# Performance work log

Measured on AMD Instinct MI355X. Metric: run time of the kernel, lower is better.

The kernel has to match this reference:

```python
import math
import jax, jax.numpy as jnp
from jax import lax
import numpy as np

D_MODEL = 1024
BATCH = 4
SEQ = 4096
DEPTH = 2

HEAD_DIM = 64
BRANCH_WIDTH = D_MODEL // 2
N_BRANCHES = 4
Q_BLOCK = 128
FOX_HEADS = BRANCH_WIDTH // HEAD_DIM
LRU_BLOCKS = 8
LRU_BLOCK_DIM = BRANCH_WIDTH // LRU_BLOCKS
CONV_WIDTH = 4
LRU_C = 8.0
NSA_HEADS = BRANCH_WIDTH // HEAD_DIM
NSA_KV_HEADS = 2
NSA_GROUP = NSA_HEADS // NSA_KV_HEADS
NSA_KV_WIDTH = NSA_KV_HEADS * HEAD_DIM
CMP_BLOCK = 32
CMP_STRIDE = 16
CMP_HIDDEN = 2 * HEAD_DIM
SLC_BLOCK = 64
SLC_TOPK = 16
SLC_LOCAL = 2
SLC_FORCE_SCORE = 1e6
WINDOW = 512
SG_CHUNK = 128
SG_GROUPS = 8
SG_GROUP_DIM = BRANCH_WIDTH // SG_GROUPS

NORM_EPS = 1e-6
NEG_INF = -1e30


def _in_split_sizes():
    W = BRANCH_WIDTH
    return (W, W, W, FOX_HEADS, W,
            W, W,
            W, NSA_KV_WIDTH, NSA_KV_WIDTH, NSA_KV_WIDTH,
            NSA_KV_WIDTH, NSA_KV_WIDTH, NSA_KV_WIDTH,
            3 * NSA_HEADS, W,
            W, W, W,
            N_BRANCHES * D_MODEL)


def rms_norm(x, g):
    x32 = x.astype(jnp.float32)
    y = x32 * lax.rsqrt(jnp.mean(x32 * x32, axis=-1, keepdims=True) + NORM_EPS)
    return (y * g.astype(jnp.float32)).astype(x.dtype)


def layer_norm(x, g):
    x32 = x.astype(jnp.float32)
    mu = jnp.mean(x32, axis=-1, keepdims=True)
    xc = x32 - mu
    y = xc * lax.rsqrt(jnp.mean(xc * xc, axis=-1, keepdims=True) + NORM_EPS)
    return (y * g.astype(jnp.float32)).astype(x.dtype)


def masked_softmax(s, mask):
    p = jax.nn.softmax(jnp.where(mask, s, NEG_INF), axis=-1)
    return jnp.where(mask, p, 0.0)


def fox_attention(q, k, v, f_logit):
    B, S, H, dh = q.shape
    n_blk = S // Q_BLOCK
    scale = 1.0 / math.sqrt(dh)
    c = jnp.cumsum(jax.nn.log_sigmoid(f_logit.astype(jnp.float32)), axis=1)
    c_k = c.transpose(0, 2, 1)[:, :, None, :]
    qb = q.reshape(B, n_blk, Q_BLOCK, H, dh).transpose(1, 0, 2, 3, 4)
    cb = c.reshape(B, n_blk, Q_BLOCK, H).transpose(1, 0, 2, 3)
    pos_k = jnp.arange(S)

    def block(args):
        q_i, c_i, i = args
        t = i * Q_BLOCK + jnp.arange(Q_BLOCK)
        s = jnp.einsum('bqhd,bkhd->bhqk', q_i, k).astype(jnp.float32) * scale
        s = s + c_i.transpose(0, 2, 1)[..., None] - c_k
        p = masked_softmax(s, pos_k[None, :] <= t[:, None])
        return jnp.einsum('bhqk,bkhd->bqhd', p.astype(v.dtype), v)

    out = lax.map(block, (qb, cb, jnp.arange(n_blk)))
    return out.transpose(1, 0, 2, 3, 4).reshape(B, S, H, dh)


def rg_lru(xb, conv_w, conv_b, w_a, b_a, w_x, b_x, lam):
    B, S, W = xb.shape
    xc = lax.conv_general_dilated(
        xb, conv_w.reshape(CONV_WIDTH, 1, W).astype(xb.dtype), window_strides=(1,),
        padding=[(CONV_WIDTH - 1, 0)], dimension_numbers=('NWC', 'WIO', 'NWC'),
        feature_group_count=W) + conv_b
    xh = xc.reshape(B, S, LRU_BLOCKS, LRU_BLOCK_DIM)
    r = jax.nn.sigmoid((jnp.einsum('bsnd,nde->bsne', xh, w_a).reshape(B, S, W) + b_a).astype(jnp.float32))
    i_g = jax.nn.sigmoid((jnp.einsum('bsnd,nde->bsne', xh, w_x).reshape(B, S, W) + b_x).astype(jnp.float32))
    log_a = -LRU_C * r * jax.nn.softplus(-lam.astype(jnp.float32))
    a = jnp.exp(log_a)
    b = jnp.sqrt(-jnp.expm1(2.0 * log_a)) * (i_g * xc.astype(jnp.float32))

    def combine(left, right):
        a_l, b_l = left
        a_r, b_r = right
        return a_l * a_r, a_r * b_l + b_r

    _, h = lax.associative_scan(combine, (a, b), axis=1)
    return h.astype(xb.dtype)


def _cmp_slc_overlap(n_cmp, n_slc):
    c0 = np.arange(n_cmp) * CMP_STRIDE
    s0 = np.arange(n_slc) * SLC_BLOCK
    ov = np.minimum(c0[:, None] + CMP_BLOCK, s0[None, :] + SLC_BLOCK) - np.maximum(c0[:, None], s0[None, :])
    return (np.clip(ov, 0, None) / CMP_BLOCK).astype(np.float32)


def nsa_attention(q, k_cmp, v_cmp, k_slc, v_slc, k_win, v_win, gates,
                  kn_g, cmp_pos, wk1, wk2, wv1, wv2):
    B, S, H, dh = q.shape
    G, R = NSA_KV_HEADS, NSA_GROUP
    scale = 1.0 / math.sqrt(dh)
    n_cmp = (S - CMP_BLOCK) // CMP_STRIDE + 1
    blk_idx = np.arange(n_cmp)[:, None] * CMP_STRIDE + np.arange(CMP_BLOCK)[None, :]
    cmp_end = jnp.asarray(blk_idx[:, -1])

    def compress(t, w1, w2):
        tb = t[:, blk_idx] + cmp_pos[None, None, :, None, :]
        tb = tb.transpose(0, 1, 3, 2, 4).reshape(B, n_cmp, G, CMP_BLOCK * dh)
        return jax.nn.silu(tb @ w1) @ w2

    k_c = rms_norm(compress(k_cmp, wk1, wk2), kn_g)
    v_c = compress(v_cmp, wv1, wv2)
    n_slc = S // SLC_BLOCK
    top_k = min(SLC_TOPK, n_slc)
    overlap = jnp.asarray(_cmp_slc_overlap(n_cmp, n_slc))
    ks_blk = rms_norm(k_slc, kn_g).reshape(B, n_slc, SLC_BLOCK, G, dh).transpose(0, 3, 1, 2, 4)
    vs_blk = v_slc.reshape(B, n_slc, SLC_BLOCK, G, dh).transpose(0, 3, 1, 2, 4)
    kw_pad = jnp.pad(rms_norm(k_win, kn_g), ((0, 0), (WINDOW, 0), (0, 0), (0, 0)))
    vw_pad = jnp.pad(v_win, ((0, 0), (WINDOW, 0), (0, 0), (0, 0)))
    span = WINDOW + Q_BLOCK

    n_blk = S // Q_BLOCK
    qg = q.reshape(B, n_blk, Q_BLOCK, G, R, dh).transpose(1, 0, 2, 3, 4, 5)
    gb = gates.reshape(B, n_blk, Q_BLOCK, 3, H).transpose(1, 0, 2, 3, 4)
    b_ix = jnp.arange(B)[:, None, None, None]
    g_ix = jnp.arange(G)[None, :, None, None]
    j = jnp.arange(n_slc)

    def block(args):
        q_i, g_i, i = args
        t = i * Q_BLOCK + jnp.arange(Q_BLOCK)
        s_c = jnp.einsum('bqgrd,bcgd->bgrqc', q_i, k_c).astype(jnp.float32) * scale
        p_c = masked_softmax(s_c, cmp_end[None, :] <= t[:, None])
        o_c = jnp.einsum('bgrqc,bcgd->bqgrd', p_c.astype(v_c.dtype), v_c)
        imp = jnp.einsum('bgrqc,cj->bgqj', p_c, overlap)
        jt = t // SLC_BLOCK
        valid = j[None, :] <= jt[:, None]
        forced = (j[None, :] == 0) | (valid & (j[None, :] > jt[:, None] - SLC_LOCAL))
        score = jnp.where(forced, SLC_FORCE_SCORE, jnp.where(valid, imp, -1.0))
        top_val, top_idx = lax.top_k(score, top_k)
        k_sel = ks_blk[b_ix, g_ix, top_idx]
        v_sel = vs_blk[b_ix, g_ix, top_idx]
        key_pos = top_idx[..., None] * SLC_BLOCK + jnp.arange(SLC_BLOCK)
        m_s = (top_val >= 0.0)[..., None] & (key_pos <= t[None, None, :, None, None])
        s_s = jnp.einsum('bqgrd,bgqkld->bgrqkl', q_i, k_sel).astype(jnp.float32) * scale
        n_sel = top_k * SLC_BLOCK
        p_s = masked_softmax(s_s.reshape(B, G, R, Q_BLOCK, n_sel), m_s.reshape(B, G, 1, Q_BLOCK, n_sel))
        o_s = jnp.einsum('bgrqn,bgqnd->bqgrd', p_s.astype(v_sel.dtype),
                         v_sel.reshape(B, G, Q_BLOCK, n_sel, dh))
        k_wi = lax.dynamic_slice_in_dim(kw_pad, i * Q_BLOCK, span, axis=1)
        v_wi = lax.dynamic_slice_in_dim(vw_pad, i * Q_BLOCK, span, axis=1)
        pos_w = i * Q_BLOCK - WINDOW + jnp.arange(span)
        m_w = (pos_w[None, :] >= 0) & (pos_w[None, :] <= t[:, None]) & (pos_w[None, :] > t[:, None] - WINDOW)
        s_w = jnp.einsum('bqgrd,bkgd->bgrqk', q_i, k_wi).astype(jnp.float32) * scale
        p_w = masked_softmax(s_w, m_w)
        o_w = jnp.einsum('bgrqk,bkgd->bqgrd', p_w.astype(v_wi.dtype), v_wi)
        g = g_i.reshape(B, Q_BLOCK, 3, G, R)[..., None]
        return g[:, :, 0] * o_c + g[:, :, 1] * o_s + g[:, :, 2] * o_w

    out = lax.map(block, (qg, gb, jnp.arange(n_blk)))
    return out.transpose(1, 0, 2, 3, 4, 5).reshape(B, S, H * dh)


def spatial_gating(u, v, ln_g, w_s, b_s):
    B, S, W = u.shape
    n_chunk = S // SG_CHUNK
    u = jax.nn.gelu(u, approximate=False)
    v = layer_norm(jax.nn.gelu(v, approximate=False), ln_g)
    vc = v.reshape(B, n_chunk, SG_CHUNK, SG_GROUPS, SG_GROUP_DIM)
    causal = jnp.tril(jnp.ones((SG_CHUNK, SG_CHUNK), dtype=w_s.dtype))
    mixed = jnp.einsum('gts,bcsgd->bctgd', w_s * causal, vc) + b_s.T[None, None, :, :, None]
    return u * mixed.reshape(B, S, W)


def hybrid_layer(x, norm_g, w_in, b_forget, qn_a, kn_a, conv_w, conv_b, w_rg_a, b_rg_a,
                 w_rg_x, b_rg_x, lru_lambda, qn_c, kn_c, cmp_pos, cmp_k_w1, cmp_k_w2,
                 cmp_v_w1, cmp_v_w2, ln_v_g, w_spatial, b_spatial, w_branch, w_out):
    B, S, D = x.shape
    W = BRANCH_WIDTH
    xn = rms_norm(x, norm_g)
    z = xn @ w_in
    split_at = np.cumsum(_in_split_sizes())[:-1].tolist()
    (qa, ka, va, fa, ga, xb, gb, qc, kcc, vcc, ksc, vsc, kwc, vwc, gate_c, gc,
     ud, vd, gd, mg) = jnp.split(z, split_at, axis=-1)
    heads = lambda t, n: t.reshape(B, S, n, HEAD_DIM)
    y_a = fox_attention(rms_norm(heads(qa, FOX_HEADS), qn_a), rms_norm(heads(ka, FOX_HEADS), kn_a),
                        heads(va, FOX_HEADS), fa + b_forget).reshape(B, S, W)
    y_b = rg_lru(xb, conv_w, conv_b, w_rg_a, b_rg_a, w_rg_x, b_rg_x, lru_lambda)
    y_c = nsa_attention(rms_norm(heads(qc, NSA_HEADS), qn_c),
                        heads(kcc, NSA_KV_HEADS), heads(vcc, NSA_KV_HEADS),
                        heads(ksc, NSA_KV_HEADS), heads(vsc, NSA_KV_HEADS),
                        heads(kwc, NSA_KV_HEADS), heads(vwc, NSA_KV_HEADS),
                        jax.nn.sigmoid(gate_c).reshape(B, S, 3, NSA_HEADS),
                        kn_c, cmp_pos, cmp_k_w1, cmp_k_w2, cmp_v_w1, cmp_v_w2)
    y_d = spatial_gating(ud, vd, ln_v_g, w_spatial, b_spatial)
    ys = jnp.stack([y_a * jax.nn.silu(ga), y_b * jax.nn.silu(gb),
                    y_c * jax.nn.silu(gc), y_d * jax.nn.silu(gd)], axis=2)
    proj = jnp.einsum('bsnw,nwd->bsnd', ys, w_branch)
    merged = jnp.sum(jax.nn.sigmoid(mg.reshape(B, S, N_BRANCHES, D)) * proj, axis=2)
    return x + merged @ w_out


def setup_inputs(seed: int = 0) -> dict:
    key = jax.random.key(seed)
    ks = iter(jax.random.split(key, 32))
    L, D, W, dh = DEPTH, D_MODEL, BRANCH_WIDTH, HEAD_DIM

    def nrm(shape, scale):
        return jax.random.normal(next(ks), shape, jnp.float32) * scale
# ... rest of the reference not shown
```

## Files before the change

kernel.hip:

```cpp
#include <hip/hip_runtime.h>
#include <hip/hip_cooperative_groups.h>
#include <cstdio>
namespace cg = cooperative_groups;

typedef unsigned short u16;
typedef unsigned long long u64;
typedef short bf16x8 __attribute__((ext_vector_type(8)));
typedef short s16x4 __attribute__((ext_vector_type(4)));
typedef float f32x16 __attribute__((ext_vector_type(16)));
typedef __bf16 bf2_t __attribute__((ext_vector_type(2)));
typedef float f2_t __attribute__((ext_vector_type(2)));

#define DI __device__ __forceinline__
#define MFMA(a, b, c) __builtin_amdgcn_mfma_f32_32x32x16_bf16((a), (b), (c), 0, 0, 0)

#define S_ 4096
#define T_ 16384
#define ZS 6528
#define QA 0
#define KA 512
#define VA 1024
#define GA 1536
#define XB 2048
#define GB 2560
#define QC 3072
#define KCC 3584
#define VCC 3712
#define KSC 3840
#define VSC 3968
#define KWC 4096
#define VWC 4224
#define GC 4352
#define UD 4864
#define VD 5376
#define GD 5888
#define FA 6400
#define GATEC 6408
#define LOG2E 1.4426950408889634f
#define QSCALE (0.125f * LOG2E)
#define NEGBIG (-1e30f)
#define LDS_BYTES 73728
#ifndef REP_P0
#define REP_P0 1
#endif
#ifndef REP_P1
#define REP_P1 1
#endif
#ifndef REP_P2
#define REP_P2 1
#endif
#ifndef P2_MASK
#define P2_MASK 31
#endif
#ifndef REP_P5
#define REP_P5 1
#endif
#ifndef REP_P3
#define REP_P3 1
#endif
#ifndef P3_MASK
#define P3_MASK 15
#endif
#ifndef REP_P4
#define REP_P4 1
#endif

struct Params {
  const float *x, *norm_g, *w_in, *b_forget, *qn_a, *kn_a, *conv_w, *conv_b, *w_rg_a, *b_rg_a, *w_rg_x, *b_rg_x,
      *lru_lambda, *qn_c, *kn_c, *cmp_pos, *cmp_k_w1, *cmp_k_w2, *cmp_v_w1, *cmp_v_w2, *ln_v_g, *w_spatial,
      *b_spatial, *w_branch, *w_out;
  float* out;
  int* ctr;
  u16 *z, *xn, *WinT, *WgT, *WbT, *WoT;
  float *cbuf, *lrusum;
  u16 *kc, *vc;
  uint4* blkscr;
  u16* W1T;
  float* pospart;
  unsigned* bar;
};

DI unsigned pk2(float a, float b) { f2_t v = {a, b}; bf2_t r = __builtin_convertvector(v, bf2_t); return __builtin_bit_cast(unsigned, r); }
DI float bflo(unsigned u) { return __uint_as_float(u << 16); }
DI float bfhi(unsigned u) { return __uint_as_float(u & 0xffff0000u); }
DI float bf2f(u16 v) { return __uint_as_float(((unsigned)v) << 16); }
DI u16 f2bf(float x) { return (u16)(pk2(x, 0.f) & 0xffffu); }
DI float sigmoidf_(float x) { return 1.f / (1.f + __expf(-x)); }
DI float siluf_(float x) { return x / (1.f + __expf(-x)); }
DI float geluf_(float x) { return 0.5f * x * (1.f + erff(x * 0.70710678118654752f)); }
DI float shx(float v, int lane, int mask) {
  return __int_as_float(__builtin_amdgcn_ds_bpermute((lane ^ mask) << 2, __float_as_int(v)));
}
DI float wave_sum(float v, int lane) {
#pragma unroll
  for (int o = 32; o > 0; o >>= 1) v += shx(v, lane, o);
  return v;
}
DI int TID() { int t = threadIdx.x; asm volatile("" : "+v"(t)); return t; }
DI int pop_item(int* ctr, int* slot) {
  __syncthreads();
  if (threadIdx.x == 0) *slot = atomicAdd(ctr, 1);
  __syncthreads();
  return *slot;
}

#define LDT 72
#define GEMM_GL1(P, i_, kt_)                                                                           \
  P##a##i_ = *(const uint4*)(Ag + (size_t)(row0 + 32 * i_) * lda + (size_t)(kt_) * akstep + cc * 8);   \
  P##b##i_ = *(const uint4*)(Bg + (size_t)(row0 + 32 * i_) * ldb + (kt_) * 64 + cc * 8);
#define GEMM_GLOAD(P, kt_) { GEMM_GL1(P, 0, kt_) GEMM_GL1(P, 1, kt_) GEMM_GL1(P, 2, kt_) GEMM_GL1(P, 3, kt_) }
#define GEMM_LS1(P, i_, buf_)                                                                  \
  *(uint4*)(As + (buf_) * 128 * LDT + (row0 + 32 * i_) * LDT + cc * 8) = P##a##i_;              \
  *(uint4*)(Bs + (buf_) * 128 * LDT + (row0 + 32 * i_) * LDT + cc * 8) = P##b##i_;
#define GEMM_LSTORE(P, buf_) { GEMM_LS1(P, 0, buf_) GEMM_LS1(P, 1, buf_) GEMM_LS1(P, 2, buf_) GEMM_LS1(P, 3, buf_) }
#define GEMM_COMPUTE(buf_)                                                                               \
  {                                                                                                      \
    const u16* a_ = As + (buf_) * 128 * LDT + (wm * 64 + r) * LDT + 8 * h;                               \
    const u16* b_ = Bs + (buf_) * 128 * LDT + (wn * 64 + r) * LDT + 8 * h;                               \
    _Pragma("unroll") for (int ks = 0; ks < 4; ++ks) {                                                   \
      const bf16x8 a0 = *(const bf16x8*)(a_ + ks * 16);                                                  \
      const bf16x8 a1 = *(const bf16x8*)(a_ + 32 * LDT + ks * 16);                                       \
      const bf16x8 b0 = *(const bf16x8*)(b_ + ks * 16);                                                  \
      const bf16x8 b1 = *(const bf16x8*)(b_ + 32 * LDT + ks * 16);                                       \
      acc[0][0] = MFMA(b0, a0, acc[0][0]);                                                               \
      acc[0][1] = MFMA(b1, a0, acc[0][1]);                                                               \
      acc[1][0] = MFMA(b0, a1, acc[1][0]);                                                               \
      acc[1][1] = MFMA(b1, a1, acc[1][1]);                                                               \
    }                                                                                                    \
  }
template <bool DEEP>
DI void gemm_mainloop_t(const u16* __restrict__ Ag, int lda, const u16* __restrict__ Bg, int ldb, int K, char* ldsraw,
                        f32x16 (&acc)[2][2], int akstep) {
  const int tid = TID(), lane = tid & 63, w = tid >> 6, wm = w >> 1, wn = w & 1, r = lane & 31, h = lane >> 5;
  u16* As = (u16*)ldsraw;
  u16* Bs = As + 2 * 128 * LDT;
  uint4 xa0, xa1, xa2, xa3, xb0, xb1, xb2, xb3;
  const int nk = K >> 6;
  const int row0 = tid >> 3, cc = tid & 7;
  if (DEEP) {
    uint4 ya0, ya1, ya2, ya3, yb0, yb1, yb2, yb3;
    GEMM_GLOAD(x, 0);
    GEMM_GLOAD(y, 1);
    GEMM_LSTORE(x, 0);
    __syncthreads();
    for (int kt = 0; kt < nk; kt += 2) {
      if (kt + 2 < nk) GEMM_GLOAD(x, kt + 2);
      GEMM_COMPUTE(0);
      GEMM_LSTORE(y, 1);
      __syncthreads();
      if (kt + 3 < nk) GEMM_GLOAD(y, kt + 3);
      GEMM_COMPUTE(1);
      if (kt + 2 < nk) GEMM_LSTORE(x, 0);
      __syncthreads();
    }
  } else {
    GEMM_GLOAD(x, 0);
    GEMM_LSTORE(x, 0);
    __syncthreads();
    for (int kt = 0; kt < nk; kt += 2) {
      GEMM_GLOAD(x, kt + 1);
      GEMM_COMPUTE(0);
      GEMM_LSTORE(x, 1);
      __syncthreads();
      if (kt + 2 < nk) GEMM_GLOAD(x, kt + 2);
      GEMM_COMPUTE(1);
      if (kt + 2 < nk) GEMM_LSTORE(x, 0);
      __syncthreads();
    }
  }
}
DI void gemm_mainloop(const u16* __restrict__ Ag, int lda, const u16* __restrict__ Bg, int ldb, int K, char* ldsraw,
                      f32x16 (&acc)[2][2], int akstep = 64) {
  gemm_mainloop_t<true>(Ag, lda, Bg, ldb, K, ldsraw, acc, akstep);
}
DI void gemm_mainloop_shallow(const u16* __restrict__ Ag, int lda, const u16* __restrict__ Bg, int ldb, int K, char* ldsraw,
                              f32x16 (&acc)[2][2]) {
  gemm_mainloop_t<false>(Ag, lda, Bg, ldb, K, ldsraw, acc, 64);
}

DI void zero_acc(f32x16 (&acc)[2][2]) {
#pragma unroll
  for (int a = 0; a < 2; ++a)
#pragma unroll
    for (int b = 0; b < 2; ++b)
#pragma unroll
      for (int i = 0; i < 16; ++i) acc[a][b][i] = 0.f;
}

DI int win_srccol(int n) {
  if (n < 1536) return n;
  if (n < 4352) return n + 8;
  if (n < 6400) return n + 32;
  if (n < 6408) return 1536 + (n - 6400);
  if (n < 6432) return 4360 + (n - 6408);
  return -1;
}
DI void transpose_tile(const float* __restrict__ src, int sld, int k0, int n0, int kind, u16* __restrict__ dst, int dld,
                       char* ldsraw) {
  float* t = (float*)ldsraw;
  const int tid = TID();
  {
    const int nn = tid & 63, kq = tid >> 6;
    const int n = n0 + nn;
    const int sc = (kind == 0) ? win_srccol(n) : ((kind == 1) ? 6432 + n : n);
#pragma unroll
    for (int i = 0; i < 16; ++i) {
      const int kk = kq * 16 + i;
      t[kk * 65 + nn] = (sc >= 0) ? src[(size_t)(k0 + kk) * sld + sc] : 0.f;
    }
  }
  __syncthreads();
  {
    const int nn = tid >> 2, ks = (tid & 3) * 16;
    unsigned o[8];
#pragma unroll
    for (int i = 0; i < 8; ++i) o[i] = pk2(t[(ks + 2 * i) * 65 + nn], t[(ks + 2 * i + 1) * 65 + nn]);
    uint4* d = (uint4*)(dst + (size_t)(n0 + nn) * dld + k0 + ks);
    d[0] = make_uint4(o[0], o[1], o[2], o[3]);
    d[1] = make_uint4(o[4], o[5], o[6], o[7]);
  }
  __syncthreads();
}

DI void phase0(const Params& p, int l, const float* __restrict__ xin, char* lds) {
  const int NI = 1632 + 1024 + 512 + 256 + 256 + 128 + 64;
  for (int it = blockIdx.x; it < NI; it += gridDim.x) {
    if (it < 1632) {
      transpose_tile(p.w_in + (size_t)l * 1024 * 10528, 10528, (it & 15) * 64, (it >> 4) * 64, 0, p.WinT, 1024, lds);
    } else if (it < 2656) {
      const int j = it - 1632;
      transpose_tile(p.w_in + (size_t)l * 1024 * 10528, 10528, (j & 15) * 64, (j >> 4) * 64, 1, p.WgT, 1024, lds);
    } else if (it < 3168) {
      const int j = it - 2656;
      const int n = j >> 7;
      transpose_tile(p.w_branch + ((size_t)(l * 4 + n) * 512) * 1024, 1024, (j & 7) * 64, ((j >> 3) & 15) * 64, 2,
                     p.WbT + (size_t)n * 1024 * 512, 512, lds);
    } else if (it < 3424) {
      const int j = it - 3168;
      transpose_tile(p.w_out + (size_t)l * 1024 * 1024, 1024, (j & 15) * 64, (j >> 4) * 64, 2, p.WoT, 1024, lds);
    } else if (it >= 3808) {
      const int j = it - 3808, kv = j >> 5, kc = j & 31;
      const int tid = TID(), n = tid & 127, kh = tid >> 7;
      const float* w1 = (kv ? p.cmp_v_w1 : p.cmp_k_w1) + (size_t)l * 2048 * 128;
      const float* pos = p.cmp_pos + l * 2048;
      float a = 0.f;
#pragma unroll 8
      for (int k = kc * 64 + kh * 32; k < kc * 64 + kh * 32 + 32; ++k) a += pos[k] * w1[(size_t)k * 128 + n];
      float* tmp = (float*)lds;
      tmp[tid] = a;
      __syncthreads();
      if (tid < 128) p.pospart[(size_t)(kv * 32 + kc) * 128 + tid] = tmp[tid] + tmp[tid + 128];
      __syncthreads();
    } else if (it >= 3680) {
      const int j = it - 3680;
      const int kv = j >> 6;
      transpose_tile((kv ? p.cmp_v_w1 : p.cmp_k_w1) + (size_t)l * 2048 * 128, 128, (j & 31) * 64, ((j >> 5) & 1) * 64, 2,
                     p.W1T + (size_t)kv * 128 * 2048, 2048, lds);
    } else {
      const int j = it - 3424;
      const int lane = TID() & 63, w = TID() >> 6;
      const float* g = p.norm_g + l * 1024;
      for (int i = 0; i < 16; ++i) {
        const int tok = j * 64 + w * 16 + i;
        const float* xr = xin + (size_t)tok * 1024;
        float4 v[4];
        float ss = 0.f;
#pragma unroll
        for (int q = 0; q < 4; ++q) {
          v[q] = *(const float4*)(xr + lane * 4 + 256 * q);
          ss += v[q].x * v[q].x + v[q].y * v[q].y + v[q].z * v[q].z + v[q].w * v[q].w;
        }
        ss = wave_sum(ss, lane);
        const float rs = rsqrtf(ss * (1.f / 1024.f) + 1e-6f);
#pragma unroll
        for (int q = 0; q < 4; ++q) {
          const float4 gg = *(const float4*)(g + lane * 4 + 256 * q);
          uint2 o;
          o.x = pk2(v[q].x * rs * gg.x, v[q].y * rs * gg.y);
          o.y = pk2(v[q].z * rs * gg.z, v[q].w * rs * gg.w);
          *(uint2*)(p.xn + (size_t)tok * 1024 + lane * 4 + 256 * q) = o;
        }
      }
    }
  }
}

DI void phase1(const Params& p, char* lds) {
  const int tid = TID(), lane = tid & 63, w = tid >> 6, wm = w >> 1, wn = w & 1, r = lane & 31, h = lane >> 5;
  for (int tile = blockIdx.x; tile < 128 * 51; tile += gridDim.x) {
    const int grp = tile / (32 * 51), rem = tile % (32 * 51);
    const int nt = rem >> 5, mt = grp * 32 + (rem & 31);
    f32x16 acc[2][2];
    zero_acc(acc);
    gemm_mainloop(p.xn + (size_t)mt * 128 * 1024, 1024, p.WinT + (size_t)nt * 128 * 1024, 1024, 1024, lds, acc);
#pragma unroll
    for (int mi = 0; mi < 2; ++mi) {
      const size_t row = (size_t)mt * 128 + wm * 64 + mi * 32 + r;
#pragma unroll
      for (int ni = 0; ni < 2; ++ni) {
#pragma unroll
        for (int a = 0; a < 4; ++a) {
          const int col = nt * 128 + wn * 64 + ni * 32 + 8 * a + 4 * h;
          uint2 o;
          o.x = pk2(acc[mi][ni][4 * a], acc[mi][ni][4 * a + 1]);
          o.y = pk2(acc[mi][ni][4 * a + 2], acc[mi][ni][4 * a + 3]);
          *(uint2*)(p.z + row * ZS + col) = o;
        }
      }
    }
  }
}

DI void phase4(const Params& p, char* lds) {
  const int tid = TID(), lane = tid & 63, w = tid >> 6, wm = w >> 1, wn = w & 1, r = lane & 31, h = lane >> 5;
  for (int tile = blockIdx.x; tile < 128 * 8; tile += gridDim.x) {
    const int nt = tile & 7, mt = tile >> 3;
    f32x16 mg[2][2];
    zero_acc(mg);
#pragma unroll 1
    for (int n = 0; n < 4; ++n) {
      f32x16 acc[2][2];
      zero_acc(acc);
      gemm_mainloop_shallow(p.xn + (size_t)mt * 128 * 1024, 1024, p.WgT + ((size_t)n * 1024 + nt * 128) * 1024, 1024, 1024, lds,
                    acc);
      uint4* scr = p.blkscr + (size_t)blockIdx.x * 8 * 256 + tid;
#pragma unroll
      for (int a = 0; a < 2; ++a)
#pragma unroll
        for (int b = 0; b < 2; ++b)
#pragma unroll
          for (int i = 0; i < 2; ++i) {
            uint4 o;
            o.x = pk2(sigmoidf_(acc[a][b][8 * i]), sigmoidf_(acc[a][b][8 * i + 1]));
            o.y = pk2(sigmoidf_(acc[a][b][8 * i + 2]), sigmoidf_(acc[a][b][8 * i + 3]));
            o.z = pk2(sigmoidf_(acc[a][b][8 * i + 4]), sigmoidf_(acc[a][b][8 * i + 5]));
            o.w = pk2(sigmoidf_(acc[a][b][8 * i + 6]), sigmoidf_(acc[a][b][8 * i + 7]));
            scr[((a * 2 + b) * 2 + i) * 256] = o;
          }
      zero_acc(acc);
      const int yoff = (n == 0) ? GA : ((n == 1) ? GB : ((n == 2) ? GC : GD));
      gemm_mainloop_shallow(p.z + (size_t)mt * 128 * ZS + yoff, ZS, p.WbT + ((size_t)n * 1024 + nt * 128) * 512, 512, 512, lds,
                    acc);
#pragma unroll
      for (int a = 0; a < 2; ++a)
#pragma unroll
        for (int b = 0; b < 2; ++b)
#pragma unroll
          for (int i = 0; i < 2; ++i) {
            const uint4 o = scr[((a * 2 + b) * 2 + i) * 256];
            mg[a][b][8 * i] += bflo(o.x) * acc[a][b][8 * i];
            mg[a][b][8 * i + 1] += bfhi(o.x) * acc[a][b][8 * i + 1];
            mg[a][b][8 * i + 2] += bflo(o.y) * acc[a][b][8 * i + 2];
            mg[a][b][8 * i + 3] += bfhi(o.y) * acc[a][b][8 * i + 3];
            mg[a][b][8 * i + 4] += bflo(o.z) * acc[a][b][8 * i + 4];
            mg[a][b][8 * i + 5] += bfhi(o.z) * acc[a][b][8 * i + 5];
            mg[a][b][8 * i + 6] += bflo(o.w) * acc[a][b][8 * i + 6];
            mg[a][b][8 * i + 7] += bfhi(o.w) * acc[a][b][8 * i + 7];
          }
    }
#pragma unroll
    for (int mi = 0; mi < 2; ++mi) {
      const size_t row = (size_t)mt * 128 + wm * 64 + mi * 32 + r;
#pragma unroll
      for (int ni = 0; ni < 2; ++ni)
#pragma unroll
        for (int a = 0; a < 4; ++a) {
          const int col = nt * 128 + wn * 64 + ni * 32 + 8 * a + 4 * h;
          uint2 o;
          o.x = pk2(mg[mi][ni][4 * a], mg[mi][ni][4 * a + 1]);
          o.y = pk2(mg[mi][ni][4 * a + 2], mg[mi][ni][4 * a + 3]);
          *(uint2*)(p.z + row * ZS + col) = o;
        }
    }
  }
}

DI void phase5(const Params& p, const float* xin, float* xout, char* lds) {
  const int tid = TID(), lane = tid & 63, w = tid >> 6, wm = w >> 1, wn = w & 1, r = lane & 31, h = lane >> 5;
  for (int tile = blockIdx.x; tile < 128 * 8; tile += gridDim.x) {
    const int nt = tile & 7, mt = tile >> 3;
    f32x16 acc[2][2];
    zero_acc(acc);
    gemm_mainloop(p.z + (size_t)mt * 128 * ZS, ZS, p.WoT + (size_t)nt * 128 * 1024, 1024, 1024, lds, acc);
#pragma unroll
    for (int mi = 0; mi < 2; ++mi) {
      const size_t row = (size_t)mt * 128 + wm * 64 + mi * 32 + r;
#pragma unroll
      for (int ni = 0; ni < 2; ++ni)
#pragma unroll
        for (int a = 0; a < 4; ++a) {
          const int col = nt * 128 + wn * 64 + ni * 32 + 8 * a + 4 * h;
          float4 xv = *(const float4*)(xin + row * 1024 + col);
          xv.x += acc[mi][ni][4 * a];
          xv.y += acc[mi][ni][4 * a + 1];
          xv.z += acc[mi][ni][4 * a + 2];
          xv.w += acc[mi][ni][4 * a + 3];
          *(float4*)(xout + row * 1024 + col) = xv;
        }
    }
  }
}

DI void compress_item(const Params& p, int l, int item, char* lds) {
  const int kv = item & 1, half = (item >> 1) & 1, g = (item >> 2) & 1, b = item >> 3;
  const int tid = TID(), lane = tid & 63, w = tid >> 6, wm = w >> 1, wn = w & 1, r = lane & 31, h = lane >> 5;
  const float* w2 = (kv ? p.cmp_v_w2 : p.cmp_k_w2) + (size_t)l * 128 * 64;
  float* posw = (float*)lds;
  {
    if (tid < 128) {
      float a = 0.f;
#pragma unroll 8
      for (int kc = 0; kc < 32; ++kc) a += p.pospart[(size_t)(kv * 32 + kc) * 128 + tid];
      posw[tid] = a;
    }
    __syncthreads();
  }
  float pw[2][16];
#pragma unroll
  for (int ni = 0; ni < 2; ++ni)
#pragma unroll
    for (int i = 0; i < 16; ++i) pw[ni][i] = posw[wn * 64 + ni * 32 + (i & 3) + 8 * (i >> 2) + 4 * h];
  __syncthreads();
  f32x16 acc[2][2];
  zero_acc(acc);
  const u16* Ag = p.z + ((size_t)b * S_ + 16 * (half * 128)) * ZS + (kv ? VCC : KCC) + g * 64;
  gemm_mainloop(Ag, 16 * ZS, p.W1T + (size_t)kv * 128 * 2048, 2048, 2048, lds, acc, ZS);
  float* hid = (float*)lds;
#pragma unroll
  for (int mi = 0; mi < 2; ++mi)
#pragma unroll
    for (int ni = 0; ni < 2; ++ni)
#pragma unroll
      for (int i = 0; i < 16; ++i) {
        const int row = wm * 64 + mi * 32 + r, col = wn * 64 + ni * 32 + (i & 3) + 8 * (i >> 2) + 4 * h;
        hid[row * 132 + col] = siluf_(acc[mi][ni][i] + pw[ni][i]);
      }
  __syncthreads();
  {
    const int e = tid & 63, rq = tid >> 6;
    float o[32];
#pragma unroll
    for (int i = 0; i < 32; ++i) o[i] = 0.f;
    for (int n = 0; n < 128; n += 4) {
      const float w0 = w2[n * 64 + e], w1v = w2[(n + 1) * 64 + e], w2v = w2[(n + 2) * 64 + e], w3 = w2[(n + 3) * 64 + e];
#pragma unroll
      for (int i = 0; i < 32; ++i) {
        const float4 hv = *(const float4*)(hid + (rq * 32 + i) * 132 + n);
        o[i] += hv.x * w0 + hv.y * w1v + hv.z * w2v + hv.w * w3;
      }
    }
    const float gk = p.kn_c[l * 64 + e];
#pragma unroll
    for (int i = 0; i < 32; ++i) {
      const int c = half * 128 + rq * 32 + i;
      float v = o[i];
      if (kv == 0) {
        const float ss = wave_sum(v * v, lane);
        v = v * rsqrtf(ss * (1.f / 64.f) + 1e-6f) * gk;
      }
      if (c >= 255) v = 0.f;
      u16* dst = (kv ? p.vc : p.kc) + ((size_t)(b * 2 + g) * 256 + c) * 64 + e;
      *dst = f2bf(v);
    }
  }
}

DI void lru_item(const Params& p, int l, int item, int pass, char* lds, int dry = 0) {
  const int n = item & 7, chunk = (item >> 3) & 63, b = item >> 9;
  float* xcs = (float*)lds;
  float* segP = xcs + 64 * 64;
  float* segH = segP + 256;
  const int tid = TID(), ch = tid & 63, tq = tid >> 6;
  const int chg = n * 64 + ch;
  const int t0 = chunk * 64 + tq * 16;
  const u16* zb = p.z + (size_t)b * S_ * ZS + XB + chg;
  const float* cw = p.conv_w + l * 4 * 512;
  const float w0 = cw[chg], w1 = cw[512 + chg], w2 = cw[1024 + chg], w3 = cw[1536 + chg];
  const float cb = p.conv_b[l * 512 + chg];
  float xm3 = (t0 >= 3) ? bf2f(zb[(size_t)(t0 - 3) * ZS]) : 0.f;
  float xm2 = (t0 >= 2) ? bf2f(zb[(size_t)(t0 - 2) * ZS]) : 0.f;
  float xm1 = (t0 >= 1) ? bf2f(zb[(size_t)(t0 - 1) * ZS]) : 0.f;
  float xc[16];
#pragma unroll
  for (int i = 0; i < 16; ++i) {
    const float cur = bf2f(zb[(size_t)(t0 + i) * ZS]);
    xc[i] = cb + w0 * xm3 + w1 * xm2 + w2 * xm1 + w3 * cur;
    xm3 = xm2; xm2 = xm1; xm1 = cur;
    xcs[(tq * 16 + i) * 64 + ch] = xc[i];
  }
  __syncthreads();
  float aA[16], aX[16];
#pragma unroll
  for (int i = 0; i < 16; ++i) { aA[i] = 0.f; aX[i] = 0.f; }
  const float* wa = p.w_rg_a + ((size_t)(l * 8 + n) * 64) * 64 + ch;
  const float* wx = p.w_rg_x + ((size_t)(l * 8 + n) * 64) * 64 + ch;
  for (int d = 0; d < 64; d += 4) {
    const float wa0 = wa[d * 64], wa1 = wa[(d + 1) * 64], wa2 = wa[(d + 2) * 64], wa3 = wa[(d + 3) * 64];
    const float wx0 = wx[d * 64], wx1 = wx[(d + 1) * 64], wx2 = wx[(d + 2) * 64], wx3 = wx[(d + 3) * 64];
#pragma unroll
    for (int i = 0; i < 16; ++i) {
      const float4 xv = *(const float4*)(xcs + (tq * 16 + i) * 64 + d);
      aA[i] += xv.x * wa0 + xv.y * wa1 + xv.z * wa2 + xv.w * wa3;
      aX[i] += xv.x * wx0 + xv.y * wx1 + xv.z * wx2 + xv.w * wx3;
    }
  }
  const float ba = p.b_rg_a[l * 512 + chg], bx = p.b_rg_x[l * 512 + chg], lam = p.lru_lambda[l * 512 + chg];
  const float sp = fmaxf(-lam, 0.f) + __logf(1.f + __expf(-fabsf(lam)));
  float P = 1.f, H = 0.f;
#pragma unroll
  for (int i = 0; i < 16; ++i) {
    const float rr = sigmoidf_(aA[i] + ba), ig = sigmoidf_(aX[i] + bx);
    const float la = -8.f * rr * sp;
    const float a = __expf(la);
    const float x2 = 2.f * la;
    const float em = (x2 > -0.1f) ? -x2 * (1.f + x2 * (0.5f + x2 * (0.16666667f + x2 * 0.041666667f))) : 1.f - __expf(x2);
    const float bb = sqrtf(fmaxf(em, 0.f)) * ig * xc[i];
    aA[i] = a; aX[i] = bb;
    H = a * H + bb;
    P *= a;
  }
  segP[tq * 64 + ch] = P;
  segH[tq * 64 + ch] = H;
  __syncthreads();
  if (pass == 1) {
    if (tq == 3) {
      float Pt = 1.f, Ht = 0.f;
#pragma unroll
      for (int s = 0; s < 4; ++s) { Ht = segP[s * 64 + ch] * Ht + segH[s * 64 + ch]; Pt *= segP[s * 64 + ch]; }
      float2 o; o.x = Pt; o.y = Ht;
      *(float2*)(p.lrusum + ((size_t)(b * 64 + chunk) * 512 + chg) * 2) = o;
    }
  } else {
    float hh = 0.f;
    for (int c = 0; c < chunk; ++c) {
      const float2 s = *(const float2*)(p.lrusum + ((size_t)(b * 64 + c) * 512 + chg) * 2);
      hh = s.x * hh + s.y;
    }
    for (int s = 0; s < tq; ++s) hh = segP[s * 64 + ch] * hh + segH[s * 64 + ch];
    u16* zg = p.z + ((size_t)b * S_ + t0) * ZS + GB + chg;
#pragma unroll
    for (int i = 0; i < 16; ++i) {
      hh = aA[i] * hh + aX[i];
      const float gt = bf2f(zg[(size_t)i * ZS]);
      u16* dst = dry ? ((u16*)(p.blkscr + (size_t)blockIdx.x * 8 * 256 + tid) + (i & 7)) : (zg + (size_t)i * ZS);
      *dst = f2bf(hh * siluf_(gt));
    }
  }
}

DI void cumsum_item(const Params& p, int l, int item, char* lds) {
  const int hd = item & 7, b = item >> 3;
  float* part = (float*)lds;
  const int tid = TID();
  const float bfv = p.b_forget[l * 8 + hd];
  const u16* zf = p.z + ((size_t)b * S_ + tid * 16) * ZS + FA + hd;
  float v[16], run = 0.f;
#pragma unroll
  for (int i = 0; i < 16; ++i) {
    const float f = bf2f(zf[(size_t)i * ZS]) + bfv;
    const float ls = fminf(f, 0.f) - __logf(1.f + __expf(-fabsf(f)));
    run += ls;
    v[i] = run;
  }
  part[tid] = run;
  __syncthreads();
  float pre = 0.f;
  for (int i = 0; i < tid; ++i) pre += part[i];
  float* dst = p.cbuf + (size_t)(b * 8 + hd) * S_ + tid * 16;
#pragma unroll
  for (int i = 0; i < 16; ++i) dst[i] = (pre + v[i]) * LOG2E;
}

DI void headnorm_item(const Params& p, int l, int item, int dry = 0) {
  const int tid = TID();
  for (int i = 0; i < 7; ++i) {
    const int vid = tid + 256 * i;
    const int tokl = vid / 28, hv = vid % 28;
    const size_t tok = (size_t)item * 64 + tokl;
    int col; const float* g; float sc = 1.f;
    if (hv < 8) { col = QA + hv * 64; g = p.qn_a + l * 64; sc = QSCALE; }
    else if (hv < 16) { col = KA + (hv - 8) * 64; g = p.kn_a + l * 64; }
    else if (hv < 24) { col = QC + (hv - 16) * 64; g = p.qn_c + l * 64; sc = QSCALE; }
    else if (hv < 26) { col = KSC + (hv - 24) * 64; g = p.kn_c + l * 64; }
    else { col = KWC + (hv - 26) * 64; g = p.kn_c + l * 64; }
    uint4* ptr = (uint4*)(p.z + tok * ZS + col);
    uint4 v[8];
    float ss = 0.f;
#pragma unroll
    for (int q = 0; q < 8; ++q) {
      v[q] = ptr[q];
      const unsigned uu[4] = {v[q].x, v[q].y, v[q].z, v[q].w};
#pragma unroll
      for (int e = 0; e < 4; ++e) { const float a = bflo(uu[e]), c = bfhi(uu[e]); ss += a * a + c * c; }
    }
    const float rs = rsqrtf(ss * (1.f / 64.f) + 1e-6f) * sc;
#pragma unroll
    for (int q = 0; q < 8; ++q) {
      const unsigned uu[4] = {v[q].x, v[q].y, v[q].z, v[q].w};
      unsigned oo[4];
#pragma unroll
      for (int e = 0; e < 4; ++e)
        oo[e] = pk2(bflo(uu[e]) * rs * g[q * 8 + 2 * e], bfhi(uu[e]) * rs * g[q * 8 + 2 * e + 1]);
      uint4* dp = dry ? (p.blkscr + (size_t)blockIdx.x * 8 * 256 + tid + (q & 7) * 256) : (ptr + q);
      *dp = make_uint4(oo[0], oo[1], oo[2], oo[3]);
    }
  }
}

DI void sgprep_item(const Params& p, int l, int item, int dry = 0) {
  const int lane = TID() & 63, w = TID() >> 6;
  const float* g = p.ln_v_g + l * 512 + lane * 8;
  for (int i = 0; i < 16; ++i) {
    const size_t tok = (size_t)item * 64 + w * 16 + i;
    uint4* ptr = (uint4*)(p.z + tok * ZS + VD + lane * 8);
    const uint4 v = *ptr;
    const unsigned uu[4] = {v.x, v.y, v.z, v.w};
    float f[8];
    float s = 0.f;
#pragma unroll
    for (int e = 0; e < 4; ++e) { f[2 * e] = geluf_(bflo(uu[e])); f[2 * e + 1] = geluf_(bfhi(uu[e])); s += f[2 * e] + f[2 * e + 1]; }
    const float mu = wave_sum(s, lane) * (1.f / 512.f);
    float q = 0.f;
#pragma unroll
    for (int e = 0; e < 8; ++e) { f[e] -= mu; q += f[e] * f[e]; }
    const float rs = rsqrtf(wave_sum(q, lane) * (1.f / 512.f) + 1e-6f);
    unsigned oo[4];
#pragma unroll
    for (int e = 0; e < 4; ++e) oo[e] = pk2(f[2 * e] * rs * g[2 * e], f[2 * e + 1] * rs * g[2 * e + 1]);
    uint4* dp = dry ? (p.blkscr + (size_t)blockIdx.x * 8 * 256 + TID()) : ptr;
    *dp = make_uint4(oo[0], oo[1], oo[2], oo[3]);
  }
}

DI void sg_item(const Params& p, int l, int item, char* lds, int dry) {
  const int g = item & 7, chunk = (item >> 3) & 31, b = item >> 8;
  u16* vn = (u16*)lds;
  const int tid = TID(), lane = tid & 63, w = tid >> 6, r = lane & 31, h = lane >> 5;
  const size_t tokbase = (size_t)b * S_ + chunk * 128;
#pragma unroll
  for (int i = 0; i < 4; ++i) {
    const int id = tid + 256 * i, row = id >> 3, c = id & 7;
    *(uint4*)(vn + row * 72 + c * 8) = *(const uint4*)(p.z + (tokbase + row) * ZS + VD + g * 64 + c * 8);
  }
  __syncthreads();
  const int t = 32 * w + r;
  const float* wr = p.w_spatial + (((size_t)(l * 8 + g) * 128) + t) * 128;
  const int q4 = (lane & 15) >> 2, p4 = lane & 3, blk = (lane >> 4) & 1;
  f32x16 acc[2];
#pragma unroll
  for (int i = 0; i < 16; ++i) { acc[0][i] = 0.f; acc[1][i] = 0.f; }
  const int nks = 2 * (w + 1);
  for (int ks = 0; ks < nks; ++ks) {
    const int s0 = ks * 16 + 8 * h;
    const float4 w0 = *(const float4*)(wr + s0);
    const float4 w1 = *(const float4*)(wr + s0 + 4);
    float wv[8] = {w0.x, w0.y, w0.z, w0.w, w1.x, w1.y, w1.z, w1.w};
#pragma unroll
    for (int j = 0; j < 8; ++j) wv[j] = (s0 + j <= t) ? wv[j] : 0.f;
    const uint4 uu = make_uint4(pk2(wv[0], wv[1]), pk2(wv[2], wv[3]), pk2(wv[4], wv[5]), pk2(wv[6], wv[7]));
    const bf16x8 bfr = __builtin_bit_cast(bf16x8, uu);
#pragma unroll
    for (int db = 0; db < 2; ++db) {
      const u16* vp = vn + (ks * 16 + 8 * h + q4) * 72 + db * 32 + 16 * blk + 4 * p4;
      const s16x4 lo = __builtin_amdgcn_ds_read_tr16_b64_v4i16((__attribute__((address_space(3))) s16x4*)(vp));
      const s16x4 hi = __builtin_amdgcn_ds_read_tr16_b64_v4i16((__attribute__((address_space(3))) s16x4*)(vp + 4 * 72));
      const bf16x8 afr = __builtin_shufflevector(lo, hi, 0, 1, 2, 3, 4, 5, 6, 7);
      acc[db] = MFMA(afr, bfr, acc[db]);
    }
  }
  const float bsv = p.b_spatial[(l * 8 + g) * 128 + t];
  u16* zr = p.z + (tokbase + t) * ZS;
#pragma unroll
  for (int db = 0; db < 2; ++db)
#pragma unroll
    for (int a4 = 0; a4 < 4; ++a4) {
      const int d = db * 32 + 8 * a4 + 4 * h;
      const uint2 uv = *(const uint2*)(zr + UD + g * 64 + d);
      uint2* gp = (uint2*)(zr + GD + g * 64 + d);
      const uint2 gv = *gp;
      uint2 o;
      o.x = pk2(geluf_(bflo(uv.x)) * (acc[db][4 * a4] + bsv) * siluf_(bflo(gv.x)),
                geluf_(bfhi(uv.x)) * (acc[db][4 * a4 + 1] + bsv) * siluf_(bfhi(gv.x)));
      o.y = pk2(geluf_(bflo(uv.y)) * (acc[db][4 * a4 + 2] + bsv) * siluf_(bflo(gv.y)),
                geluf_(bfhi(uv.y)) * (acc[db][4 * a4 + 3] + bsv) * siluf_(bfhi(gv.y)));
      if (dry) gp = (uint2*)(p.blkscr + (size_t)blockIdx.x * 8 * 256 + tid + ((db * 4 + a4) >> 1) * 256) + (a4 & 1);
      *gp = o;
    }
}

#define LDK 72
#define OFF_CK 36864
#define OFF_IMP 37376
#define OFF_SEL (OFF_IMP + 64 * 65 * 4)
#define OFF_WUNI (OFF_SEL + 512)
#define OFF_TL (OFF_WUNI + 64)
enum { M_FOX = 0, M_CMP = 1, M_CMP2 = 2, M_SLC = 3, M_WIN = 4 };

template <int MODE>
DI void attn_run(char* lds, const u16* __restrict__ Kg, const u16* __restrict__ Vg, int kstride,
                 const float* __restrict__ cgl, int nt, int first_tile, const bf16x8 (&qf)[2][4], f32x16 (&O)[2][2],
                 float (&m)[2], float (&l)[2], const int (&qpos)[2], const float (&cq)[2], const u64 (&selb)[2],
                 const float (&linv)[2], int wq0) {
  const int tid = TID(), lane = tid & 63, w = tid >> 6, r = lane & 31, h = lane >> 5;
  u16* Ks = (u16*)lds;
  u16* Vs = Ks + 2 * 64 * LDK;
  float* cks = (float*)(lds + OFF_CK);
  float* imp = (float*)(lds + OFF_IMP);
  const int* tlist = (const int*)(lds + OFF_TL);
  uint4 rk0, rk1, rv0 = make_uint4(0, 0, 0, 0), rv1 = make_uint4(0, 0, 0, 0);
  float rc = 0.f;
  const int lrow = tid >> 3, lcc = tid & 7;
  const int q4 = (lane & 15) >> 2, p4 = lane & 3, blk = (lane >> 4) & 1;

#define KEY0_OF(i_) ((MODE == M_SLC) ? tlist[(i_)] * 64 : ((MODE == M_FOX) ? (nt - 1 - (i_)) * 64 : (first_tile + (i_)) * 64))
#define ALOAD(i_)                                                                               \
  {                                                                                             \
    const int k0_ = KEY0_OF(i_);                                                                \
    rk0 = *(const uint4*)(Kg + (size_t)(k0_ + lrow) * kstride + lcc * 8);                       \
    rk1 = *(const uint4*)(Kg + (size_t)(k0_ + lrow + 32) * kstride + lcc * 8);                  \
    if (MODE != M_CMP2) {                                                                       \
      rv0 = *(const uint4*)(Vg + (size_t)(k0_ + lrow) * kstride + lcc * 8);                     \
      rv1 = *(const uint4*)(Vg + (size_t)(k0_ + lrow + 32) * kstride + lcc * 8);                \
    }                                                                                           \
    if (MODE == M_FOX && tid < 64) rc = cgl[k0_ + tid];                                         \
  }
#define ASTORE(b_)                                                                              \
  {                                                                                             \
    *(uint4*)(Ks + (b_) * 64 * LDK + lrow * LDK + lcc * 8) = rk0;                               \
    *(uint4*)(Ks + (b_) * 64 * LDK + (lrow + 32) * LDK + lcc * 8) = rk1;                        \
    if (MODE != M_CMP2) {                                                                       \
      *(uint4*)(Vs + (b_) * 64 * LDK + lrow * LDK + lcc * 8) = rv0;                             \
      *(uint4*)(Vs + (b_) * 64 * LDK + (lrow + 32) * LDK + lcc * 8) = rv1;                      \
    }                                                                                           \
    if (MODE == M_FOX && tid < 64) cks[(b_) * 64 + tid] = rc;                                   \
  }

  ALOAD(0);
  ASTORE(0);
  __syncthreads();
  for (int it = 0; it < nt; ++it) {
    if (it + 1 < nt) ALOAD(it + 1);
    const int key0 = KEY0_OF(it);
    const u16* Kt = Ks + (it & 1) * 64 * LDK;
    const u16* Vt = Vs + (it & 1) * 64 * LDK;
    const float* ckt = cks + (it & 1) * 64;
#pragma unroll 1
    for (int kb = 0; kb < 2; ++kb) {
      const int kbase = key0 + kb * 32;
      bool need = true;
      if (MODE == M_FOX || MODE == M_SLC) need = (kbase <= wq0 + 63);
      if (MODE == M_WIN) need = (kbase <= wq0 + 63) && (kbase + 31 > wq0 - 512);
      if (MODE == M_CMP) need = (16 * kbase + 31 <= wq0 + 63);
      float mainv[2][4], spill[2][4];
      if (need) {
        bool domask = true;
        if (MODE == M_FOX || MODE == M_SLC) domask = (kbase + 31 > wq0);
        if (MODE == M_WIN) domask = (kbase + 31 > wq0) || (kbase <= wq0 + 63 - 512);
        bf16x8 pk[2][2];
#pragma unroll
        for (int nb = 0; nb < 2; ++nb) {
          f32x16 Sn;
          if (MODE == M_FOX) {
#pragma unroll
            for (int a4 = 0; a4 < 4; ++a4) {
              const float4 c4 = *(const float4*)(ckt + kb * 32 + 8 * a4 + 4 * h);
              Sn[4 * a4] = cq[nb] - c4.x; Sn[4 * a4 + 1] = cq[nb] - c4.y; Sn[4 * a4 + 2] = cq[nb] - c4.z; Sn[4 * a4 + 3] = cq[nb] - c4.w;
            }
          } else {
#pragma unroll
            for (int i = 0; i < 16; ++i) Sn[i] = 0.f;
          }
#pragma unroll
          for (int ks = 0; ks < 4; ++ks) {
            const bf16x8 a = *(const bf16x8*)(Kt + (kb * 32 + r) * LDK + ks * 16 + 8 * h);
            Sn = MFMA(a, qf[nb][ks], Sn);
          }
          float sv[16];
          const int t = qpos[nb];
          bool sb = true;
          if (MODE == M_SLC) sb = (((selb[nb] >> (key0 >> 6)) & 1ull) != 0ull);
          if (domask) {
#pragma unroll
            for (int i = 0; i < 16; ++i) {
              const int kk = kbase + (i & 3) + 8 * (i >> 2) + 4 * h;
              bool valid;
              if (MODE == M_FOX) valid = (kk <= t);
              else if (MODE == M_CMP || MODE == M_CMP2) valid = (16 * kk + 31 <= t) && (kk < 255);
              else if (MODE == M_SLC) valid = sb && (kk <= t);
              else valid = (kk <= t) && (kk > t - 512);
              sv[i] = valid ? Sn[i] : -INFINITY;
            }
          } else {
#pragma unroll
            for (int i = 0; i < 16; ++i) sv[i] = (MODE == M_SLC) ? (sb ? Sn[i] : -INFINITY) : Sn[i];
          }
          if (MODE == M_CMP2) {
#pragma unroll
            for (int a4 = 0; a4 < 4; ++a4) {
              float pe[4];
#pragma unroll
              for (int e = 0; e < 4; ++e) pe[e] = __builtin_amdgcn_exp2f(sv[4 * a4 + e] - m[nb]) * linv[nb];
              mainv[nb][a4] = pe[0] + pe[1] + pe[2] + 0.5f * pe[3];
              spill[nb][a4] = 0.5f * pe[3];
            }
          } else {
            float mx = sv[0];
#pragma unroll
            for (int i = 1; i < 16; ++i) mx = fmaxf(mx, sv[i]);
            mx = fmaxf(mx, shx(mx, lane, 32));
            if (__any(mx > m[nb] + 8.f)) {
              const float mnew = (mx > m[nb] + 8.f) ? mx : m[nb];
              const float alpha = __builtin_amdgcn_exp2f(m[nb] - mnew);
              m[nb] = mnew;
              l[nb] *= alpha;
#pragma unroll
              for (int i = 0; i < 16; ++i) { O[0][nb][i] *= alpha; O[1][nb][i] *= alpha; }
            }
            const float mc = m[nb];
            float ps = 0.f;
#pragma unroll
            for (int i = 0; i < 16; ++i) {
              sv[i] = __builtin_amdgcn_exp2f(sv[i] - mc);
              ps += sv[i];
            }
            l[nb] += ps;
#pragma unroll
            for (int s2 = 0; s2 < 2; ++s2) {
              const unsigned u0 = pk2(sv[8 * s2], sv[8 * s2 + 1]), u1 = pk2(sv[8 * s2 + 2], sv[8 * s2 + 3]);
              const unsigned u2 = pk2(sv[8 * s2 + 4], sv[8 * s2 + 5]), u3 = pk2(sv[8 * s2 + 6], sv[8 * s2 + 7]);
              const uint4 uu = make_uint4(u0, u1, u2, u3);
              pk[nb][s2] = __builtin_bit_cast(bf16x8, uu);
            }
          }
        }
        if (MODE != M_CMP2) {
#pragma unroll
          for (int s2 = 0; s2 < 2; ++s2) {
#pragma unroll
            for (int db = 0; db < 2; ++db) {
              const u16* vp = Vt + (kb * 32 + 16 * s2 + 4 * h + q4) * LDK + db * 32 + 16 * blk + 4 * p4;
// ... 374 lines not shown
```

Baseline: 2.888 ms.

## Switch storage to fp16, use MFMA for LRU gate projections, split carry scan

```diff
diff --git a/kernel.hip b/kernel.hip
--- a/kernel.hip
+++ b/kernel.hip
@@ -8,11 +8,12 @@
 typedef short bf16x8 __attribute__((ext_vector_type(8)));
 typedef short s16x4 __attribute__((ext_vector_type(4)));
 typedef float f32x16 __attribute__((ext_vector_type(16)));
-typedef __bf16 bf2_t __attribute__((ext_vector_type(2)));
+typedef _Float16 bf2_t __attribute__((ext_vector_type(2)));
+typedef _Float16 h16x8 __attribute__((ext_vector_type(8)));
 typedef float f2_t __attribute__((ext_vector_type(2)));
 
 #define DI __device__ __forceinline__
-#define MFMA(a, b, c) __builtin_amdgcn_mfma_f32_32x32x16_bf16((a), (b), (c), 0, 0, 0)
+#define MFMA(a, b, c) __builtin_amdgcn_mfma_f32_32x32x16_f16(__builtin_bit_cast(h16x8, (a)), __builtin_bit_cast(h16x8, (b)), (c), 0, 0, 0)
 
 #define S_ 4096
 #define T_ 16384
@@ -81,9 +82,9 @@
 };
 
 DI unsigned pk2(float a, float b) { f2_t v = {a, b}; bf2_t r = __builtin_convertvector(v, bf2_t); return __builtin_bit_cast(unsigned, r); }
-DI float bflo(unsigned u) { return __uint_as_float(u << 16); }
-DI float bfhi(unsigned u) { return __uint_as_float(u & 0xffff0000u); }
-DI float bf2f(u16 v) { return __uint_as_float(((unsigned)v) << 16); }
+DI float bflo(unsigned u) { return (float)__builtin_bit_cast(bf2_t, u)[0]; }
+DI float bfhi(unsigned u) { return (float)__builtin_bit_cast(bf2_t, u)[1]; }
+DI float bf2f(u16 v) { return (float)__builtin_bit_cast(_Float16, v); }
 DI u16 f2bf(float x) { return (u16)(pk2(x, 0.f) & 0xffffu); }
 DI float sigmoidf_(float x) { return 1.f / (1.f + __expf(-x)); }
 DI float siluf_(float x) { return x / (1.f + __expf(-x)); }
@@ -467,9 +468,15 @@
 
 DI void lru_item(const Params& p, int l, int item, int pass, char* lds, int dry = 0) {
   const int n = item & 7, chunk = (item >> 3) & 63, b = item >> 9;
-  float* xcs = (float*)lds;
-  float* segP = xcs + 64 * 64;
+  u16* X = (u16*)lds;
+  u16* Wa = X + 64 * 72;
+  u16* Wx = Wa + 64 * 72;
+  float* preA = (float*)(lds + 3 * 64 * 72 * 2);
+  float* preX = preA + 64 * 64;
+  float* segP = preX + 64 * 64;
   float* segH = segP + 256;
+  float* carA = segH + 256;
+  float* carB = carA + 256;
   const int tid = TID(), ch = tid & 63, tq = tid >> 6;
   const int chg = n * 64 + ch;
   const int t0 = chunk * 64 + tq * 16;
@@ -486,24 +493,53 @@
     const float cur = bf2f(zb[(size_t)(t0 + i) * ZS]);
     xc[i] = cb + w0 * xm3 + w1 * xm2 + w2 * xm1 + w3 * cur;
     xm3 = xm2; xm2 = xm1; xm1 = cur;
-    xcs[(tq * 16 + i) * 64 + ch] = xc[i];
+    X[(tq * 16 + i) * 72 + ch] = f2bf(xc[i]);
+  }
+  {
+    const float4* ga = (const float4*)(p.w_rg_a + ((size_t)(l * 8 + n) * 64) * 64);
+    const float4* gx = (const float4*)(p.w_rg_x + ((size_t)(l * 8 + n) * 64) * 64);
+#pragma unroll
+    for (int i = 0; i < 4; ++i) {
+      const int idx = tid + 256 * i, d = idx >> 4, e = (idx & 15) * 4;
+      const float4 va = ga[idx], vx = gx[idx];
+      uint2 oa, ox;
+      oa.x = pk2(va.x, va.y); oa.y = pk2(va.z, va.w);
+      ox.x = pk2(vx.x, vx.y); ox.y = pk2(vx.z, vx.w);
+      *(uint2*)(Wa + d * 72 + e) = oa;
+      *(uint2*)(Wx + d * 72 + e) = ox;
+    }
+  }
+  __syncthreads();
+  {
+    const int lane = tid & 63, r = lane & 31, h = lane >> 5, mt = tq >> 1, nt = tq & 1;
+    const int q4 = (lane & 15) >> 2, p4 = lane & 3, blk = (lane >> 4) & 1;
+    f32x16 accA, accX;
+#pragma unroll
+    for (int i = 0; i < 16; ++i) { accA[i] = 0.f; accX[i] = 0.f; }
+#pragma unroll
+    for (int ks = 0; ks < 4; ++ks) {
+      const bf16x8 af = *(const bf16x8*)(X + (mt * 32 + r) * 72 + ks * 16 + 8 * h);
+      const int woff = (ks * 16 + 8 * h + q4) * 72 + nt * 32 + 16 * blk + 4 * p4;
+      const s16x4 alo = __builtin_amdgcn_ds_read_tr16_b64_v4i16((__attribute__((address_space(3))) s16x4*)(Wa + woff));
+      const s16x4 ahi = __builtin_amdgcn_ds_read_tr16_b64_v4i16((__attribute__((address_space(3))) s16x4*)(Wa + woff + 4 * 72));
+      const s16x4 xlo = __builtin_amdgcn_ds_read_tr16_b64_v4i16((__attribute__((address_space(3))) s16x4*)(Wx + woff));
+      const s16x4 xhi = __builtin_amdgcn_ds_read_tr16_b64_v4i16((__attribute__((address_space(3))) s16x4*)(Wx + woff + 4 * 72));
+      const bf16x8 ba_ = __builtin_shufflevector(alo, ahi, 0, 1, 2, 3, 4, 5, 6, 7);
+      const bf16x8 bx_ = __builtin_shufflevector(xlo, xhi, 0, 1, 2, 3, 4, 5, 6, 7);
+      accA = MFMA(af, ba_, accA);
+      accX = MFMA(af, bx_, accX);
+    }
+#pragma unroll
+    for (int i = 0; i < 16; ++i) {
+      const int t = mt * 32 + (i & 3) + 8 * (i >> 2) + 4 * h;
+      preA[t * 64 + nt * 32 + r] = accA[i];
+      preX[t * 64 + nt * 32 + r] = accX[i];
+    }
   }
   __syncthreads();
   float aA[16], aX[16];
 #pragma unroll
-  for (int i = 0; i < 16; ++i) { aA[i] = 0.f; aX[i] = 0.f; }
-  const float* wa = p.w_rg_a + ((size_t)(l * 8 + n) * 64) * 64 + ch;
-  const float* wx = p.w_rg_x + ((size_t)(l * 8 + n) * 64) * 64 + ch;
-  for (int d = 0; d < 64; d += 4) {
-    const float wa0 = wa[d * 64], wa1 = wa[(d + 1) * 64], wa2 = wa[(d + 2) * 64], wa3 = wa[(d + 3) * 64];
-    const float wx0 = wx[d * 64], wx1 = wx[(d + 1) * 64], wx2 = wx[(d + 2) * 64], wx3 = wx[(d + 3) * 64];
-#pragma unroll
-    for (int i = 0; i < 16; ++i) {
-      const float4 xv = *(const float4*)(xcs + (tq * 16 + i) * 64 + d);
-      aA[i] += xv.x * wa0 + xv.y * wa1 + xv.z * wa2 + xv.w * wa3;
-      aX[i] += xv.x * wx0 + xv.y * wx1 + xv.z * wx2 + xv.w * wx3;
-    }
-  }
+  for (int i = 0; i < 16; ++i) { aA[i] = preA[(tq * 16 + i) * 64 + ch]; aX[i] = preX[(tq * 16 + i) * 64 + ch]; }
   const float ba = p.b_rg_a[l * 512 + chg], bx = p.b_rg_x[l * 512 + chg], lam = p.lru_lambda[l * 512 + chg];
   const float sp = fmaxf(-lam, 0.f) + __logf(1.f + __expf(-fabsf(lam)));
   float P = 1.f, H = 0.f;
@@ -531,11 +567,22 @@
       *(float2*)(p.lrusum + ((size_t)(b * 64 + chunk) * 512 + chg) * 2) = o;
     }
   } else {
+    {
+      const int lo = (chunk * tq) >> 2, hi = (chunk * (tq + 1)) >> 2;
+      float cA = 1.f, cB = 0.f;
+#pragma unroll 4
+      for (int c = lo; c < hi; ++c) {
+        const float2 sm = *(const float2*)(p.lrusum + ((size_t)(b * 64 + c) * 512 + chg) * 2);
+        cB = sm.x * cB + sm.y;
+        cA *= sm.x;
+      }
+      carA[tq * 64 + ch] = cA;
+      carB[tq * 64 + ch] = cB;
+    }
+    __syncthreads();
     float hh = 0.f;
-    for (int c = 0; c < chunk; ++c) {
-      const float2 s = *(const float2*)(p.lrusum + ((size_t)(b * 64 + c) * 512 + chg) * 2);
-      hh = s.x * hh + s.y;
-    }
+#pragma unroll
+    for (int s = 0; s < 4; ++s) hh = carA[s * 64 + ch] * hh + carB[s * 64 + ch];
     for (int s = 0; s < tq; ++s) hh = segP[s * 64 + ch] * hh + segH[s * 64 + ch];
     u16* zg = p.z + ((size_t)b * S_ + t0) * ZS + GB + chg;
 #pragma unroll
```

Measured after the change: 2.702 ms. -6.4%, faster.
